# Kernel tuning notes

Hardware: AMD Instinct MI355X
Metric: run time of the kernel (lower is better)

Reference implementation:

```python
"""Hybrid diffusion / flow-matching backbone layer over latent tokens with a context prefix.

One trunk layer (DEPTH of them, stacked weights) = two adaLN-modulated residual sub-layers:
  1) parallel token-mixer branches with sigmoid-gated merge (Griffin-style):
     - branch A: multi-head latent attention (DeepSeek-V3 style low-rank q / kv, decoupled
       rotary key with 2-D axial rotary over the latent grid, QK-norm); latent queries attend
       in one softmax to all latent keys + all context keys, context queries attend to context keys.
     - branch B: FNet Fourier mixing: Re(FFT2 over (positions, group channels)) per channel group,
       context and latent as separate sequences, then a linear map.
     One combined input projection feeds both branches and their gates; one output projection.
  2) expert-choice routed SwiGLU mixture of experts (16 experts, capacity factor 2), each
     sample's latent tokens (and each sample's context tokens) routed as their own set.
Inputs:  x (BATCH, SEQ, D_MODEL), c (BATCH, D_MODEL), ctx (BATCH, CTX_LEN, D_MODEL), c_ctx (D_MODEL,)
Output:  latent stream (BATCH, SEQ, D_MODEL)
"""
import jax, jax.numpy as jnp
from jax import lax

D_MODEL = 1024
BATCH = 32
SEQ = 2048
DEPTH = 1

GRID_W = 64
CTX_LEN = 256
MLA_HEADS = 8
QK_NOPE = 64
QK_ROPE = 32
QK_DIM = QK_NOPE + QK_ROPE
V_DIM = 64
Q_LORA = 384
KV_LORA = 256
ROPE_THETA = 10000.0
Q_BLOCK = 128
F_GROUPS = 4
F_GROUP_DIM = 128
D_F = F_GROUPS * F_GROUP_DIM
OFF_Q = 0
OFF_KV = OFF_Q + Q_LORA
OFF_KPE = OFF_KV + KV_LORA
OFF_F = OFF_KPE + QK_ROPE
OFF_GA = OFF_F + D_F
OFF_GB = OFF_GA + D_MODEL
N_IN = OFF_GB + D_MODEL
N_EXPERTS = 16
D_EXPERT = 512
CAPACITY_FACTOR = 2
EPS = 1e-6


def _rms(x, g):
    xf = x.astype(jnp.float32)
    y = xf * lax.rsqrt(jnp.mean(xf * xf, axis=-1, keepdims=True) + EPS)
    return (y * g.astype(jnp.float32)).astype(x.dtype)


def _modulate(h, shift, scale):
    return h * (1.0 + scale) + shift


def _axial_tables(pos_row, pos_col, dtype):
    half = QK_ROPE // 2
    n_freq = half // 2
    inv_freq = 1.0 / (ROPE_THETA ** (jnp.arange(n_freq, dtype=jnp.float32) / n_freq))

    def tab(pos):
        ang = pos.astype(jnp.float32)[:, None] * inv_freq[None, :]
        ang = jnp.concatenate([ang, ang], axis=-1)[None, :, None, :]
        return jnp.cos(ang).astype(dtype), jnp.sin(ang).astype(dtype)

    cr, sr = tab(pos_row)
    cc, scol = tab(pos_col)
    return cr, sr, cc, scol


def _rope_axis(x, cos, sin):
    x1, x2 = jnp.split(x, 2, axis=-1)
    return x * cos + jnp.concatenate([-x2, x1], axis=-1) * sin


def _rope_2d(x, tabs):
    cr, sr, cc, scol = tabs
    xr, xc = jnp.split(x, 2, axis=-1)
    return jnp.concatenate([_rope_axis(xr, cr, sr), _rope_axis(xc, cc, scol)], axis=-1)


def _mla_qkv(p, q_a_g, kv_a_g, w_q_up, w_kv_up, q_g, k_g, tabs):
    """p: combined projection (B, T, N_IN). Returns q, k (B,T,H,QK_DIM), v (B,T,H,V_DIM)."""
    B, T, _ = p.shape
    cq = _rms(p[..., OFF_Q:OFF_KV], q_a_g)
    ckv = _rms(p[..., OFF_KV:OFF_KPE], kv_a_g)
    k_pe = p[..., OFF_KPE:OFF_F]
    q = (cq @ w_q_up).reshape(B, T, MLA_HEADS, QK_DIM)
    kv = (ckv @ w_kv_up).reshape(B, T, MLA_HEADS, QK_NOPE + V_DIM)
    k_nope, v = kv[..., :QK_NOPE], kv[..., QK_NOPE:]
    k = jnp.concatenate([k_nope, jnp.broadcast_to(k_pe[:, :, None, :], (B, T, MLA_HEADS, QK_ROPE))], axis=-1)
    q = _rms(q, q_g)
    k = _rms(k, k_g)
    if tabs is not None:
        q = jnp.concatenate([q[..., :QK_NOPE], _rope_2d(q[..., QK_NOPE:], tabs)], axis=-1)
        k = jnp.concatenate([k[..., :QK_NOPE], _rope_2d(k[..., QK_NOPE:], tabs)], axis=-1)
    return q, k, v


def _attend_dense(q, k, v):
    s = jnp.einsum('bqhd,bkhd->bhqk', q, k, preferred_element_type=jnp.float32) * (QK_DIM ** -0.5)
    pr = jax.nn.softmax(s, axis=-1).astype(v.dtype)
    return jnp.einsum('bhqk,bkhd->bqhd', pr, v)


def _attend_latent(q, k_lat, v_lat, k_ctx, v_ctx):
    """Latent queries: one softmax over all latent keys + all context keys, swept in query blocks."""
    B, T, H, _ = q.shape
    k_all = jnp.concatenate([k_lat, k_ctx], axis=1)
    v_all = jnp.concatenate([v_lat, v_ctx], axis=1)
    nb = T // Q_BLOCK
    qb = jnp.moveaxis(q.reshape(B, nb, Q_BLOCK, H, QK_DIM), 1, 0)
    o = lax.map(lambda qi: _attend_dense(qi, k_all, v_all), qb)
    return jnp.moveaxis(o, 0, 1).reshape(B, T, H * V_DIM)


def _fourier(f):
    """Re(FFT2) over (positions, channels) of each channel group; f (B, T, D_F)."""
    B, T, _ = f.shape
    fg = f.reshape(B, T, F_GROUPS, F_GROUP_DIM).astype(jnp.float32)
    y = jnp.fft.fft2(fg, axes=(1, 3), norm="ortho").real
    return y.reshape(B, T, D_F).astype(f.dtype)


def _expert_choice(h, w_r, w_g, w_u, w_d):
    """Each expert picks its top-C tokens of each sample's set; h (B, T, D)."""
    B, T, D = h.shape
    cap = (CAPACITY_FACTOR * T) // N_EXPERTS
    logits = jnp.einsum('btd,de->bte', h, w_r, preferred_element_type=jnp.float32)
    aff = jax.nn.softmax(logits, axis=-1)
    gate, idx = lax.top_k(jnp.swapaxes(aff, 1, 2), cap)
    xe = jax.vmap(lambda hb, ib: hb[ib])(h, idx)
    a = jnp.einsum('becd,edf->becf', xe, w_g)
    u = jnp.einsum('becd,edf->becf', xe, w_u)
    ye = jnp.einsum('becf,efd->becd', jax.nn.silu(a) * u, w_d) * gate[..., None].astype(h.dtype)
    return jax.vmap(lambda yb, ib: jnp.zeros((T, D), yb.dtype).at[ib.reshape(-1)].add(yb.reshape(-1, D)))(ye, idx)


def _merge(p, attn_o, four_o, w_o_attn, w_fourier, w_out):
    ga = jax.nn.sigmoid(p[..., OFF_GA:OFF_GB])
    gb = jax.nn.sigmoid(p[..., OFF_GB:N_IN])
    return (ga * (attn_o @ w_o_attn) + gb * (four_o @ w_fourier)) @ w_out


def setup_inputs(seed: int = 0) -> dict:
    key = jax.random.key(seed)
    ks = jax.random.split(key, 24)
    L, D = DEPTH, D_MODEL

    def nrm(k, shape, fan_in, mult=1.0):
        return jax.random.normal(k, shape, jnp.float32) * (mult * fan_in ** -0.5)

    def gain(k, shape):
        return 1.0 + 0.02 * jax.random.normal(k, shape, jnp.float32)

    return {
        "x": jax.random.normal(ks[0], (BATCH, SEQ, D), jnp.float32),
        "c": jax.random.normal(ks[1], (BATCH, D), jnp.float32),
        "ctx": jax.random.normal(ks[2], (BATCH, CTX_LEN, D), jnp.float32),
        "c_ctx": 0.5 * jax.random.normal(ks[3], (D,), jnp.float32),
        "w_mod": nrm(ks[4], (L, D, 6 * D), D, 0.5),
        "b_mod": 0.02 * jax.random.normal(ks[5], (L, 6 * D), jnp.float32),
        "norm1_g": gain(ks[6], (L, D)),
        "w_in": nrm(ks[7], (L, D, N_IN), D),
        "q_a_norm_g": gain(ks[8], (L, Q_LORA)),
        "kv_a_norm_g": gain(ks[9], (L, KV_LORA)),
        "w_q_up": nrm(ks[10], (L, Q_LORA, MLA_HEADS * QK_DIM), Q_LORA),
        "w_kv_up": nrm(ks[11], (L, KV_LORA, MLA_HEADS * (QK_NOPE + V_DIM)), KV_LORA),
        "q_norm_g": gain(ks[12], (L, QK_DIM)),
        "k_norm_g": gain(ks[13], (L, QK_DIM)),
        "w_o_attn": nrm(ks[14], (L, MLA_HEADS * V_DIM, D), MLA_HEADS * V_DIM),
        "w_fourier": nrm(ks[15], (L, D_F, D), D_F),
        "w_out": nrm(ks[16], (L, D, D), D),
        "norm2_g": gain(ks[17], (L, D)),
        "w_router": nrm(ks[18], (L, D, N_EXPERTS), D),
        "w_e_gate": nrm(ks[19], (L, N_EXPERTS, D, D_EXPERT), D),
        "w_e_up": nrm(ks[20], (L, N_EXPERTS, D, D_EXPERT), D),
        "w_e_down": nrm(ks[21], (L, N_EXPERTS, D_EXPERT, D), D_EXPERT),
    }


def reference(x, c, ctx, c_ctx, w_mod, b_mod, norm1_g, w_in, q_a_norm_g, kv_a_norm_g,
              w_q_up, w_kv_up, q_norm_g, k_norm_g, w_o_attn, w_fourier, w_out, norm2_g,
              w_router, w_e_gate, w_e_up, w_e_down):
    T = x.shape[1]
    rows = T // GRID_W
    pos_row = jnp.repeat(jnp.arange(rows, dtype=jnp.int32), GRID_W)
    pos_col = jnp.tile(jnp.arange(GRID_W, dtype=jnp.int32), rows)
    tabs = _axial_tables(pos_row, pos_col, x.dtype)
    s_lat = jax.nn.silu(c)
    s_ctx = jax.nn.silu(c_ctx)

    for l in range(DEPTH):
        last = l == DEPTH - 1
        mod_l = (s_lat @ w_mod[l] + b_mod[l])[:, None, :]
        mod_c = s_ctx @ w_mod[l] + b_mod[l]
        sh1, sc1, g1, sh2, sc2, g2 = jnp.split(mod_l, 6, axis=-1)
        csh1, csc1, cg1, csh2, csc2, cg2 = jnp.split(mod_c, 6, axis=-1)

        h = _modulate(_rms(x, norm1_g[l]), sh1, sc1)
        hc = _modulate(_rms(ctx, norm1_g[l]), csh1, csc1)
        p = h @ w_in[l]
        pc = hc @ w_in[l]
        mla_w = (q_a_norm_g[l], kv_a_norm_g[l], w_q_up[l], w_kv_up[l], q_norm_g[l], k_norm_g[l])
        q, k, v = _mla_qkv(p, *mla_w, tabs)
        qc, kc, vc = _mla_qkv(pc, *mla_w, None)
        attn_lat = _attend_latent(q, k, v, kc, vc)
        four_lat = _fourier(p[..., OFF_F:OFF_GA])
        x = x + g1 * _merge(p, attn_lat, four_lat, w_o_attn[l], w_fourier[l], w_out[l])

        if not last:
            B = ctx.shape[0]
            attn_ctx = _attend_dense(qc, kc, vc).reshape(B, CTX_LEN, MLA_HEADS * V_DIM)
            four_ctx = _fourier(pc[..., OFF_F:OFF_GA])
            ctx = ctx + cg1 * _merge(pc, attn_ctx, four_ctx, w_o_attn[l], w_fourier[l], w_out[l])

        moe_w = (w_router[l], w_e_gate[l], w_e_up[l], w_e_down[l])
        h2 = _modulate(_rms(x, norm2_g[l]), sh2, sc2)
        x = x + g2 * _expert_choice(h2, *moe_w)
        if not last:
            hc2 = _modulate(_rms(ctx, norm2_g[l]), csh2, csc2)
            ctx = ctx + cg2 * _expert_choice(hc2, *moe_w)
    return x
```

## Files before the change

kernel.hip:

```cpp
#include <hip/hip_runtime.h>
#include <hip/hip_cooperative_groups.h>
#include <cstdio>
#include <cstring>
#include <cstdint>
namespace cg = cooperative_groups;

#define DI __device__ __forceinline__
typedef unsigned short bf16_t;
typedef short bf16x8 __attribute__((ext_vector_type(8)));
typedef float f32x16 __attribute__((ext_vector_type(16)));
#define MFMA(a, b, c) __builtin_amdgcn_mfma_f32_32x32x16_bf16((a), (b), (c), 0, 0, 0)

constexpr int NB = 32, SEQ = 2048, DM = 1024, NT = NB * SEQ, CTXL = 256, NC = NB * CTXL;
constexpr int NH = 8, QKD = 96, VD = 64, QL = 384, KVL = 256, NKEY = SEQ + CTXL;
constexpr int N_IN = 3232, NINP = 3328;
constexpr int NE = 16, DE = 512, CAP = 256;
constexpr float EPS = 1e-6f;
constexpr int LDQKV = 672, LDCKV = 288;
constexpr int NTH = 512, NWV = 8;
constexpr int SMEM_BYTES = 147456;

struct TJob {
  const float* src; bf16_t* dst; const float* scale;
  int K, ldS, n_off, n_cnt, dst_row0, mode, batch, tiles_n, tile_start, pad0;
  long src_bstride, dst_bstride;
};
constexpr int NJOBS = 10;

struct Params {
  const float *x, *c, *ctx, *c_ctx, *w_mod, *b_mod, *norm1_g, *q_norm_g, *k_norm_g, *norm2_g, *w_router;
  float* out;
  bf16_t *WinT, *WqT, *WkvT, *WoT, *WfT, *WoutT, *WguT, *WdT, *chanT, *posM;
  float *ropeTab, *mod;
  bf16_t *h, *pqkv, *pckv, *pf, *pg, *Q, *K, *Vt, *attn_o, *ABt, *four_o, *m, *h2, *hmid;
  float *aff, *gate;
  int* idx;
  int* inv;
  bf16_t* Y;
  bf16_t* x1b;
  TJob jobs[NJOBS];
  int n_ttiles, pad1;
};

typedef float f32x2v __attribute__((ext_vector_type(2)));
typedef __bf16 bf16x2v __attribute__((ext_vector_type(2)));
DI unsigned pk_bf16(float lo, float hi) { f32x2v v = {lo, hi}; bf16x2v b = __builtin_convertvector(v, bf16x2v); return __builtin_bit_cast(unsigned, b); }
DI int tid_() { int t = threadIdx.x; asm volatile("" : "+v"(t)); return t; }
DI float bf_lo(unsigned u) { return __uint_as_float(u << 16); }
DI float bf_hi(unsigned u) { return __uint_as_float(u & 0xffff0000u); }
DI bf16_t f2bf(float f) { return (bf16_t)(pk_bf16(f, 0.f) & 0xffffu); }
DI float sigmoidf_(float x) { return 1.f / (1.f + __expf(-x)); }
DI int crow(int i, int hh) { return (i & 3) + 8 * (i >> 2) + 4 * hh; }
DI float wave_sum(float v) {
#pragma unroll
  for (int o = 32; o >= 1; o >>= 1) v += __shfl_xor(v, o);
  return v;
}
DI f32x16 zero16() { f32x16 z;
#pragma unroll
  for (int i = 0; i < 16; ++i) z[i] = 0.f; return z; }
DI void wait_vm0() { asm volatile("s_waitcnt vmcnt(0)" ::: "memory"); }
DI void wait_lgkm0() { asm volatile("s_waitcnt lgkmcnt(0)" ::: "memory"); }
DI void bar_() { __builtin_amdgcn_s_barrier(); }
DI void lds_sync() { wait_lgkm0(); bar_(); }
#define GLDS(gp, lp) __builtin_amdgcn_global_load_lds((const unsigned*)(gp), (__attribute__((address_space(3))) unsigned*)(lp), 16, 0, 0)
#define SB_ __builtin_amdgcn_sched_barrier(0)

constexpr int EPI_OFF = 65536;
template <int TM, int TN, int WM, int WN, bool SUMSQ, int NST, class AF, class BF, class AFN, class BFN>
DI void gemm8x(f32x16 (&acc)[TM][TN], AF arow, BF brow, int K, char* smem, float& sumsq, bool pre, bool hasNext, AFN arowN, BFN browN) {
  constexpr int RA = 32 * TM * WM, RB = 32 * TN * WN;
  constexpr int LDR = 128, STAGE = (RA + RB) * LDR;
  static_assert(WM * WN == NWV, "waves");
  static_assert(NST * STAGE <= SMEM_BYTES, "smem");
  static_assert(NST == 2 || (NST == 3 && RA == 256 && RB == 128), "3-stage ring: 6 loads per thread per stage assumed");
  static_assert(RA <= 256 && RB <= 256 && RA % 32 == 0 && RB % 32 == 0, "shape");
  const int t = tid_(), lane = t & 63, w = t >> 6, r = lane & 31, hh = lane >> 5;
  const int wm = w % WM, wn = w / WM;
  const int row0 = t >> 3;
  const int c = (t & 7) ^ ((row0 >> 1) & 7);
  const bool a0v = row0 < RA, a1v = row0 + 64 < RA, a2v = row0 + 128 < RA, a3v = row0 + 192 < RA;
  const bool b0v = row0 < RB, b1v = row0 + 64 < RB, b2v = row0 + 128 < RB, b3v = row0 + 192 < RB;
  const bf16_t* pa0 = arow(a0v ? row0 : 0) + c * 8;
  const bf16_t* pa1 = arow(a1v ? row0 + 64 : 0) + c * 8;
  const bf16_t* pa2 = arow(a2v ? row0 + 128 : 0) + c * 8;
  const bf16_t* pa3 = arow(a3v ? row0 + 192 : 0) + c * 8;
  const bf16_t* pb0 = brow(b0v ? row0 : 0) + c * 8;
  const bf16_t* pb1 = brow(b1v ? row0 + 64 : 0) + c * 8;
  const bf16_t* pb2 = brow(b2v ? row0 + 128 : 0) + c * 8;
  const bf16_t* pb3 = brow(b3v ? row0 + 192 : 0) + c * 8;
  if (!pre) {
    char* l_ = smem + t * 16; char* m_ = l_ + RA * LDR;
    if (a0v) GLDS(pa0, l_); if (a1v) GLDS(pa1, l_ + 8192); if (a2v) GLDS(pa2, l_ + 16384); if (a3v) GLDS(pa3, l_ + 24576);
    if (b0v) GLDS(pb0, m_); if (b1v) GLDS(pb1, m_ + 8192); if (b2v) GLDS(pb2, m_ + 16384); if (b3v) GLDS(pb3, m_ + 24576);
  }
  if (NST == 3) {
    char* l_ = smem + STAGE + t * 16; char* m_ = l_ + RA * LDR;
    GLDS(pa0 + 64, l_); GLDS(pa1 + 64, l_ + 8192); GLDS(pa2 + 64, l_ + 16384); GLDS(pa3 + 64, l_ + 24576);
    GLDS(pb0 + 64, m_); GLDS(pb1 + 64, m_ + 8192);
    asm volatile("s_waitcnt vmcnt(6)" ::: "memory");
  } else wait_vm0();
  bar_();
  const int nk = K >> 6;
  const int sw = (r >> 1) & 7;
  const int aoff = (wm * TM * 32 + r) * LDR, boff = RA * LDR + (wn * TN * 32 + r) * LDR;
  auto compute = [&](const char* cur, char* nxt, bool issue, const bf16_t* q0, const bf16_t* q1, const bf16_t* q2, const bf16_t* q3,
                     const bf16_t* s0, const bf16_t* s1, const bf16_t* s2, const bf16_t* s3) {
    const char* As = cur + aoff;
    const char* Bs = cur + boff;
    char* l_ = nxt + t * 16; char* m_ = l_ + RA * LDR;
    bf16x8 a0[TM], b0[TN], a1[TM], b1[TN];
#define LOADF(A_, B_, ks) do { const int po_ = (((ks) * 2 + hh) ^ sw) * 16; \
      _Pragma("unroll") for (int tm = 0; tm < TM; ++tm) A_[tm] = *(const bf16x8*)(As + tm * 32 * LDR + po_); \
      _Pragma("unroll") for (int tn = 0; tn < TN; ++tn) B_[tn] = *(const bf16x8*)(Bs + tn * 32 * LDR + po_); } while (0)
#define MMF(A_, B_) do { if (SUMSQ) { uint4 u = __builtin_bit_cast(uint4, B_[0]); \
        float e0 = bf_lo(u.x), e1 = bf_hi(u.x), e2 = bf_lo(u.y), e3 = bf_hi(u.y), e4 = bf_lo(u.z), e5 = bf_hi(u.z), e6 = bf_lo(u.w), e7 = bf_hi(u.w); \
        sumsq += e0 * e0 + e1 * e1 + e2 * e2 + e3 * e3 + e4 * e4 + e5 * e5 + e6 * e6 + e7 * e7; } \
      _Pragma("unroll") for (int tm = 0; tm < TM; ++tm) _Pragma("unroll") for (int tn = 0; tn < TN; ++tn) acc[tm][tn] = MFMA(A_[tm], B_[tn], acc[tm][tn]); } while (0)
    LOADF(a0, b0, 0);
    LOADF(a1, b1, 1);
    SB_;
    if (issue) { if (a0v) GLDS(q0, l_); if (a1v) GLDS(q1, l_ + 8192); }
    SB_;
    __builtin_amdgcn_s_setprio(1);
    MMF(a0, b0);
    LOADF(a0, b0, 2);
    SB_;
    if (issue) { if (a2v) GLDS(q2, l_ + 16384); if (a3v) GLDS(q3, l_ + 24576); }
    SB_;
    MMF(a1, b1);
    LOADF(a1, b1, 3);
    SB_;
    if (issue) { if (b0v) GLDS(s0, m_); if (b1v) GLDS(s1, m_ + 8192); }
    SB_;
    MMF(a0, b0);
    SB_;
    if (issue) { if (b2v) GLDS(s2, m_ + 16384); if (b3v) GLDS(s3, m_ + 24576); }
    SB_;
    MMF(a1, b1);
    __builtin_amdgcn_s_setprio(0);
  };
  int sc_ = 0;
  for (int kt = 0; kt < nk - 1; ++kt) {
    SB_;
    if (NST == 2) {
      const int ko = (kt + 1) * 64;
      compute(smem + (kt & 1) * STAGE, smem + ((kt + 1) & 1) * STAGE, true, pa0 + ko, pa1 + ko, pa2 + ko, pa3 + ko, pb0 + ko, pb1 + ko, pb2 + ko, pb3 + ko);
      SB_;
      wait_vm0(); bar_();
    } else {
      const int ko = (kt + 2) * 64; const bool iss = kt + 2 < nk;
      const int sn = (sc_ == 0) ? 2 : sc_ - 1;
      compute(smem + sc_ * STAGE, smem + sn * STAGE, iss, pa0 + ko, pa1 + ko, pa2 + ko, pa3 + ko, pb0 + ko, pb1 + ko, pb2 + ko, pb3 + ko);
      SB_;
      if (iss) asm volatile("s_waitcnt vmcnt(6)" ::: "memory"); else wait_vm0();
      bar_();
      sc_ = (sc_ == 2) ? 0 : sc_ + 1;
    }
  }
  if (NST == 3) {
    SB_;
    compute(smem + sc_ * STAGE, smem, false, pa0, pa0, pa0, pa0, pa0, pa0, pa0, pa0);
    SB_;
    lds_sync();
  } else {
    const bf16_t *q0 = pa0, *q1 = pa0, *q2 = pa0, *q3 = pa0, *s0 = pa0, *s1 = pa0, *s2 = pa0, *s3 = pa0;
    if (hasNext) {
      q0 = arowN(a0v ? row0 : 0) + c * 8; q1 = arowN(a1v ? row0 + 64 : 0) + c * 8; q2 = arowN(a2v ? row0 + 128 : 0) + c * 8; q3 = arowN(a3v ? row0 + 192 : 0) + c * 8;
      s0 = browN(b0v ? row0 : 0) + c * 8; s1 = browN(b1v ? row0 + 64 : 0) + c * 8; s2 = browN(b2v ? row0 + 128 : 0) + c * 8; s3 = browN(b3v ? row0 + 192 : 0) + c * 8;
    }
    SB_;
    compute(smem + ((nk - 1) & 1) * STAGE, smem, hasNext, q0, q1, q2, q3, s0, s1, s2, s3);
    SB_;
    lds_sync();
  }
}
template <int TM, int TN, int WM, int WN, bool SUMSQ, class AF, class BF>
DI void gemm8(f32x16 (&acc)[TM][TN], AF arow, BF brow, int K, char* smem, float& sumsq) {
  gemm8x<TM, TN, WM, WN, SUMSQ, 2>(acc, arow, brow, K, smem, sumsq, false, false, arow, brow);
}
template <class AF, class BF>
DI void gemm8s3(f32x16 (&acc)[2][2], AF arow, BF brow, int K, char* smem) {
  float dummy = 0.f;
  gemm8x<2, 2, 4, 2, false, 3>(acc, arow, brow, K, smem, dummy, false, false, arow, brow);
}
template <int TM, int WM, int WN, int TNSEL, class F>
DI void stage_half(const f32x16 (&acc)[TM][2], char* tile, int pitch, F f) {
  const int t = tid_(), lane = t & 63, w = t >> 6, r = lane & 31, hh = lane >> 5;
  const int wm = w % WM, wn = w / WM;
#pragma unroll
  for (int tm = 0; tm < TM; ++tm) {
    char* d = tile + (wn * 32 + r) * pitch + (wm * TM * 32 + tm * 32 + 4 * hh) * 2;
#pragma unroll
    for (int q = 0; q < 4; ++q) {
      const f32x16& a = acc[tm][TNSEL];
      uint2 o; o.x = pk_bf16(f(a[4 * q]), f(a[4 * q + 1])); o.y = pk_bf16(f(a[4 * q + 2]), f(a[4 * q + 3]));
      *(uint2*)(d + 16 * q) = o;
    }
  }
}

template <int TM, int TN, int WM, int WN, class F>
DI void stage_tile(const f32x16 (&acc)[TM][TN], char* tile, int pitch, F f) {
  const int t = tid_(), lane = t & 63, w = t >> 6, r = lane & 31, hh = lane >> 5;
  const int wm = w % WM, wn = w / WM;
#pragma unroll
  for (int tm = 0; tm < TM; ++tm)
#pragma unroll
    for (int tn = 0; tn < TN; ++tn) {
      char* d = tile + (wn * TN * 32 + tn * 32 + r) * pitch + (wm * TM * 32 + tm * 32 + 4 * hh) * 2;
#pragma unroll
      for (int q = 0; q < 4; ++q) {
        uint2 o; o.x = pk_bf16(f(acc[tm][tn][4 * q]), f(acc[tm][tn][4 * q + 1])); o.y = pk_bf16(f(acc[tm][tn][4 * q + 2]), f(acc[tm][tn][4 * q + 3]));
        *(uint2*)(d + 16 * q) = o;
      }
    }
}
template <class RF>
DI void copy_tile(const char* tile, int pitch, int rows, int lch, RF dst, int ch0, int ch1) {
  const int t = tid_();
  const int total = rows << lch;
  for (int id = t; id < total; id += NTH) {
    const int row = id >> lch, ch = id & ((1 << lch) - 1);
    if (ch >= ch0 && ch < ch1) *(uint4*)(dst(row) + ch * 8) = *(const uint4*)(tile + row * pitch + ch * 16);
  }
}

struct TTile { const float* src; const float* scale; bf16_t* dst; int K, ldS, n0, n_cnt, k0, dst_row0, mode; };
DI TTile ttile_decode(const Params& p, int u) {
  int jb = 0;
#pragma unroll 1
  for (int q = 1; q < NJOBS; ++q) if (u >= p.jobs[q].tile_start) jb = q;
  const TJob& j = p.jobs[jb];
  const int tile = u - j.tile_start;
  const int tpb = (j.K >> 6) * j.tiles_n;
  const int bi = tile / tpb, rem = tile % tpb;
  const int kt = rem / j.tiles_n, ntile = rem % j.tiles_n;
  TTile tt;
  tt.src = j.src + (size_t)bi * j.src_bstride + j.n_off; tt.scale = j.scale; tt.dst = j.dst + (size_t)bi * j.dst_bstride;
  tt.K = j.K; tt.ldS = j.ldS; tt.n0 = ntile * 64; tt.n_cnt = j.n_cnt; tt.k0 = kt * 64; tt.dst_row0 = j.dst_row0; tt.mode = j.mode;
  return tt;
}
DI void ttile_load(const TTile& tt, int t, float (&v)[8]) {
  const int nn = t & 63, kq = t >> 6;
  const bool nvalid = (tt.n0 + nn) < tt.n_cnt;
#pragma unroll
  for (int i = 0; i < 8; ++i) {
    const int kk = kq + 8 * i;
    float x = 0.f;
    if (nvalid) { x = tt.src[(size_t)(tt.k0 + kk) * tt.ldS + tt.n0 + nn]; if (tt.scale) x *= tt.scale[tt.k0 + kk]; }
    v[i] = x;
  }
}
DI void ttile_store(const TTile& tt, int t, const float (&v)[8], char* smem) {
  bf16_t* T = (bf16_t*)smem;
  const int nn = t & 63, kq = t >> 6;
#pragma unroll
  for (int i = 0; i < 8; ++i) T[nn * 66 + kq + 8 * i] = f2bf(v[i]);
  __syncthreads();
  const int n = t >> 3, part = t & 7;
  if (tt.n0 + n < tt.n_cnt) {
    const unsigned* tp = (const unsigned*)(T + n * 66 + part * 8);
    uint4 o0; o0.x = tp[0]; o0.y = tp[1]; o0.z = tp[2]; o0.w = tp[3];
    const int f = tt.n0 + n;
    int drow;
    if (tt.mode == 0) drow = tt.dst_row0 + f;
    else drow = (f >> 7) * 256 + ((f >> 6) & 1) * 128 + (((f >> 5) & 1) * 2 + (tt.mode == 2 ? 1 : 0)) * 32 + (f & 31);
    *(uint4*)(tt.dst + (size_t)drow * tt.K + tt.k0 + part * 8) = o0;
  }
  __syncthreads();
}

DI void mod_item(const Params& p, int it, char* smem) {
  const int t = tid_(), cgi = t & 15, kg = t >> 4;
  const int j0 = it * 16;
  float* Ssm = (float*)smem;
  float* red = (float*)(smem + 33 * 128 * 4);
  float acc[33];
#pragma unroll
  for (int r = 0; r < 33; ++r) acc[r] = 0.f;
  const float* wp = p.w_mod + (size_t)(kg * 4) * 6144 + j0 + cgi;
  float n0 = wp[0], n1 = wp[6144], n2 = wp[2 * 6144], n3 = wp[3 * 6144];
#pragma unroll 1
  for (int kc = 0; kc < 8; ++kc) {
    __syncthreads();
    for (int idx = t; idx < 33 * 128; idx += NTH) {
      const int r = idx >> 7, kk = idx & 127;
      float v = (r < 32) ? p.c[r * DM + kc * 128 + kk] : p.c_ctx[kc * 128 + kk];
      Ssm[idx] = v * sigmoidf_(v);
    }
    const float w0 = n0, w1 = n1, w2 = n2, w3 = n3;
    if (kc < 7) { const float* wq = wp + (size_t)(kc + 1) * 128 * 6144; n0 = wq[0]; n1 = wq[6144]; n2 = wq[2 * 6144]; n3 = wq[3 * 6144]; }
    __syncthreads();
#pragma unroll
    for (int r = 0; r < 33; ++r) {
      const float4 s = *(const float4*)(Ssm + r * 128 + kg * 4);
      acc[r] += s.x * w0 + s.y * w1 + s.z * w2 + s.w * w3;
    }
  }
  __syncthreads();
#pragma unroll
  for (int r = 0; r < 33; ++r) red[(kg * 33 + r) * 16 + cgi] = acc[r];
  __syncthreads();
  for (int idx = t; idx < 33 * 16; idx += NTH) {
    const int r = idx >> 4, cc = idx & 15;
    float s = 0.f;
#pragma unroll
    for (int g = 0; g < 32; ++g) s += red[(g * 33 + r) * 16 + cc];
    p.mod[r * 6144 + j0 + cc] = s + p.b_mod[j0 + cc];
  }
}

DI void phase0(const Params& p, char* smem) {
  const int t = tid_();
  const int nMod = 384;
  const int nPos = 288;
  const int nMisc = 3;
  const int nT = p.n_ttiles;
  const int total = nMod + nPos + nMisc;
  float* ctab = (float*)(smem + 98304);
  for (int j = t; j < 2048; j += NTH) ctab[j] = cospif((float)j * (1.f / 1024.f));
  __syncthreads();
  for (int it = blockIdx.x; it < total; it += gridDim.x) {
    if (it < nMod) { mod_item(p, it, smem); continue; }
    int u = it - nMod;
    if (u < nPos) {
      for (int e = t; e < 8 * 256; e += NTH) {
        const int R = u * 8 + (e >> 8), c8 = (e & 255) * 8;
        const int part = R >= 1152 ? 1 : 0, k = R - part * 1152;
        float v[8];
#pragma unroll
        for (int q = 0; q < 8; ++q) {
          const int tt = c8 + q;
          v[q] = (k > 1024) ? 0.f : (part ? ctab[(k * tt - 512) & 2047] : ctab[(k * tt) & 2047]);
        }
        uint4 o; o.x = pk_bf16(v[0], v[1]); o.y = pk_bf16(v[2], v[3]); o.z = pk_bf16(v[4], v[5]); o.w = pk_bf16(v[6], v[7]);
        *(uint4*)(p.posM + (size_t)R * 2048 + c8) = o;
      }
      continue;
    }
    u -= nPos;
    if (u == 0) {
      for (int e = t; e < 256 * 128; e += NTH) {
        const int m2 = e >> 7, cc = e & 127, mm = m2 & 127;
        float v = (m2 < 128) ? ctab[(mm * cc * 16) & 2047] : ctab[(mm * cc * 16 - 512) & 2047];
        p.chanT[e] = f2bf(v);
      }
    } else if (u == 1) {
      for (int e = t; e < 64 * 8; e += NTH) {
        const int pos = e >> 3, jf = e & 7;
        const float inv = 1.0f / powf(10000.0f, (float)jf / 8.0f);
        const float ang = (float)pos * inv;
        p.ropeTab[e * 2 + 0] = cosf(ang);
        p.ropeTab[e * 2 + 1] = sinf(ang);
      }
    } else {
      uint4 z; z.x = z.y = z.z = z.w = 0u;
      uint4* dp = (uint4*)(p.WinT + (size_t)672 * DM);
      for (int e = t; e < 96 * DM / 8; e += NTH) dp[e] = z;
    }
  }
  __syncthreads();
  {
    const int G = gridDim.x;
    int u = (int)((blockIdx.x + 128u) % (unsigned)G);
    float vn[8];
    TTile tn_ = ttile_decode(p, u < nT ? u : 0);
    if (u < nT) ttile_load(tn_, t, vn);
    for (; u < nT; u += G) {
      const TTile tc = tn_;
      float vc[8];
#pragma unroll
      for (int i = 0; i < 8; ++i) vc[i] = vn[i];
      if (u + G < nT) { tn_ = ttile_decode(p, u + G); ttile_load(tn_, t, vn); }
      ttile_store(tc, t, vc, smem);
    }
  }
}

DI void phase1(const Params& p) {
  const int t_ = tid_(); const int lane = t_ & 63, w = t_ >> 6;
  const int gw = blockIdx.x * NWV + w, nw = gridDim.x * NWV;
  for (int R0 = gw; R0 < NT + NC; R0 += 2 * nw) {
    const int R1 = R0 + nw; const bool has1 = R1 < NT + NC;
    const float* src0 = (R0 < NT) ? p.x + (size_t)R0 * DM : p.ctx + (size_t)(R0 - NT) * DM;
    const float* src1 = has1 ? ((R1 < NT) ? p.x + (size_t)R1 * DM : p.ctx + (size_t)(R1 - NT) * DM) : src0;
    const float* md0 = p.mod + ((R0 < NT) ? (R0 >> 11) : 32) * 6144;
    const float* md1 = p.mod + ((has1 && R1 < NT) ? (R1 >> 11) : 32) * 6144;
    float4 v0[4], v1[4]; float s0 = 0.f, s1 = 0.f;
#pragma unroll
    for (int i = 0; i < 4; ++i) { v0[i] = *(const float4*)(src0 + lane * 4 + 256 * i); v1[i] = *(const float4*)(src1 + lane * 4 + 256 * i); }
#pragma unroll
    for (int i = 0; i < 4; ++i) { s0 += v0[i].x * v0[i].x + v0[i].y * v0[i].y + v0[i].z * v0[i].z + v0[i].w * v0[i].w; s1 += v1[i].x * v1[i].x + v1[i].y * v1[i].y + v1[i].z * v1[i].z + v1[i].w * v1[i].w; }
    s0 = wave_sum(s0); s1 = wave_sum(s1);
    const float r0 = rsqrtf(s0 * (1.f / DM) + EPS), r1 = rsqrtf(s1 * (1.f / DM) + EPS);
#pragma unroll
    for (int i = 0; i < 4; ++i) {
      const int d = lane * 4 + 256 * i;
      const float4 g = *(const float4*)(p.norm1_g + d);
      {
        const float4 sh = *(const float4*)(md0 + d), sc = *(const float4*)(md0 + 1024 + d);
        uint2 o; o.x = pk_bf16(v0[i].x * r0 * g.x * (1.f + sc.x) + sh.x, v0[i].y * r0 * g.y * (1.f + sc.y) + sh.y);
        o.y = pk_bf16(v0[i].z * r0 * g.z * (1.f + sc.z) + sh.z, v0[i].w * r0 * g.w * (1.f + sc.w) + sh.w);
        *(uint2*)(p.h + (size_t)R0 * DM + d) = o;
      }
      if (has1) {
        const float4 sh = *(const float4*)(md1 + d), sc = *(const float4*)(md1 + 1024 + d);
        uint2 o; o.x = pk_bf16(v1[i].x * r1 * g.x * (1.f + sc.x) + sh.x, v1[i].y * r1 * g.y * (1.f + sc.y) + sh.y);
        o.y = pk_bf16(v1[i].z * r1 * g.z * (1.f + sc.z) + sh.z, v1[i].w * r1 * g.w * (1.f + sc.w) + sh.w);
        *(uint2*)(p.h + (size_t)R1 * DM + d) = o;
      }
    }
  }
}

DI void phase2(const Params& p, char* smem) {
  const int xcd = blockIdx.x & 7, jl = blockIdx.x >> 3, nl = gridDim.x >> 3;
  auto decode = [&](int L, int& tokTile, int& ft) {
    if (L < 416) { const int tg = L / 104, rem = L % 104; ft = rem >> 3; tokTile = xcd * 32 + tg * 8 + (rem & 7); }
    else { const int u = L - 416; tokTile = 256 + xcd * 4 + (u >> 1); ft = 1 + (u & 1); }
  };
  bool pre = false;
  for (int L = jl; L < 416 + 8; L += nl) {
    int tokTile, ft, tokTileN = 0, ftN = 0;
    decode(L, tokTile, ft);
    const bool lat = L < 416;
    const int Ln = L + nl; const bool hasNext = Ln < 416 + 8;
    if (hasNext) decode(Ln, tokTileN, ftN);
    f32x16 acc[4][2];
#pragma unroll
    for (int a = 0; a < 4; ++a)
#pragma unroll
      for (int b = 0; b < 2; ++b) acc[a][b] = zero16();
    const bf16_t* Ab = p.WinT + (size_t)ft * 256 * DM;
    const bf16_t* Bb = p.h + (size_t)tokTile * 256 * DM;
    const bf16_t* AbN = p.WinT + (size_t)ftN * 256 * DM;
    const bf16_t* BbN = p.h + (size_t)tokTileN * 256 * DM;
    float dummy = 0.f;
    gemm8x<4, 2, 2, 4, false, 2>(acc, [&](int row) { return Ab + (size_t)row * DM; }, [&](int row) { return Bb + (size_t)row * DM; }, DM, smem, dummy,
                              pre, hasNext, [&](int row) { return AbN + (size_t)row * DM; }, [&](int row) { return BbN + (size_t)row * DM; });
    pre = hasNext;
    char* tile = smem + EPI_OFF;
    bf16_t* base; int ld, c0 = 0, c1 = 32;
    if (lat) {
      const size_t tok0 = (size_t)tokTile * 256;
      if (ft < 3) { base = p.pqkv + tok0 * LDQKV + ft * 256; ld = LDQKV; if (ft == 2) c1 = 20; }
      else if (ft < 5) { base = p.pf + tok0 * 512 + (ft - 3) * 256; ld = 512; }
      else { base = p.pg + tok0 * 2048 + (ft - 5) * 256; ld = 2048; }
    } else {
      const size_t ct0 = (size_t)(tokTile - 256) * 256;
      base = p.pckv + ct0 * LDCKV + ft * 256 - 384; ld = LDCKV;
      if (ft == 1) c0 = 16; else c1 = 20;
    }
    if (ft >= 5) stage_half<4, 2, 4, 0>(acc, tile, 528, [](float v) { return sigmoidf_(v); });
    else stage_half<4, 2, 4, 0>(acc, tile, 528, [](float v) { return v; });
    lds_sync();
    copy_tile(tile, 528, 128, 5, [&](int rl) { return base + (size_t)((rl >> 5) * 64 + (rl & 31)) * ld; }, c0, c1);
    lds_sync();
    if (ft >= 5) stage_half<4, 2, 4, 1>(acc, tile, 528, [](float v) { return sigmoidf_(v); });
    else stage_half<4, 2, 4, 1>(acc, tile, 528, [](float v) { return v; });
    lds_sync();
    copy_tile(tile, 528, 128, 5, [&](int rl) { return base + (size_t)((rl >> 5) * 64 + 32 + (rl & 31)) * ld; }, c0, c1);
  }
}

DI void rope_pair(float& x1, float& x2, const float* tab) { const float c = tab[0], s = tab[1]; const float a = x1 * c - x2 * s, b = x2 * c + x1 * s; x1 = a; x2 = b; }

DI void phase3(const Params& p, char* smem) {
  const int t = tid_(), lane = t & 63, w = t >> 6, r = lane & 31, hh = lane >> 5;
  const int nKV = 288, nQ = 256, nCh = 128;
  const int xcd = blockIdx.x & 7, jl = blockIdx.x >> 3, nl = gridDim.x >> 3;
  for (int it = jl; it < nKV + nQ + nCh; it += nl) {
    if (it < nKV) {
      const int tl_ = it >> 3, hd = it & 7;
      const bool lat = tl_ < 32;
      const bf16_t* Bb; int ldb; const bf16_t* kpeb;
      int b, key0;
      if (lat) { const int tokTile = xcd * 32 + tl_; Bb = p.pqkv + (size_t)tokTile * 256 * LDQKV + QL; ldb = LDQKV; kpeb = p.pqkv + (size_t)tokTile * 256 * LDQKV + 640; b = tokTile >> 3; key0 = (tokTile & 7) * 256; }
      else { const int ct = xcd * 4 + (tl_ - 32); Bb = p.pckv + (size_t)ct * 256 * LDCKV; ldb = LDCKV; kpeb = Bb + 256; b = ct; key0 = SEQ; }
      const bf16_t* Ab = p.WkvT + (size_t)hd * 128 * KVL;
      f32x16 acc[4][1];
#pragma unroll
      for (int a = 0; a < 4; ++a) acc[a][0] = zero16();
      float sumsq = 0.f;
      gemm8<4, 1, 1, 8, true>(acc, [&](int row) { return Ab + (size_t)row * KVL; }, [&](int row) { return Bb + (size_t)row * ldb; }, KVL, smem, sumsq);
      sumsq += __shfl_xor(sumsq, 32);
      const float ra = rsqrtf(sumsq * (1.f / KVL) + EPS);
      const int tl = w * 32 + r;
      const int key = key0 + tl;
      float kp[16];
#pragma unroll
      for (int q = 0; q < 4; ++q) {
        const uint2 u = *(const uint2*)(kpeb + (size_t)tl * ldb + 8 * q + 4 * hh);
        kp[4 * q + 0] = bf_lo(u.x); kp[4 * q + 1] = bf_hi(u.x); kp[4 * q + 2] = bf_lo(u.y); kp[4 * q + 3] = bf_hi(u.y);
      }
      float ss = 0.f;
#pragma unroll
      for (int tm = 0; tm < 4; ++tm)
#pragma unroll
        for (int i = 0; i < 16; ++i) { const float v = acc[tm][0][i] * ra; acc[tm][0][i] = v; if (tm < 2) ss += v * v; }
#pragma unroll
      for (int i = 0; i < 16; ++i) ss += kp[i] * kp[i];
      ss += __shfl_xor(ss, 32);
      const float rk = rsqrtf(ss * (1.f / QKD) + EPS);
#pragma unroll
      for (int i = 0; i < 16; ++i) kp[i] *= rk * p.k_norm_g[64 + crow(i, hh)];
      if (lat) {
        const int pos = key;
        const float* tr = p.ropeTab + ((pos >> 6) * 8 + 4 * hh) * 2;
        const float* tc = p.ropeTab + ((pos & 63) * 8 + 4 * hh) * 2;
#pragma unroll
        for (int i = 0; i < 4; ++i) { rope_pair(kp[i], kp[i + 4], tr + 2 * i); rope_pair(kp[8 + i], kp[12 + i], tc + 2 * i); }
      }
      {
        char* kt_ = smem; char* vt_ = smem + 256 * 208;
        char* kd = kt_ + tl * 208;
#pragma unroll
        for (int tm = 0; tm < 2; ++tm)
#pragma unroll
          for (int q = 0; q < 4; ++q) {
            const int f = tm * 32 + 8 * q + 4 * hh;
            const float4 g = *(const float4*)(p.k_norm_g + f);
            uint2 o; o.x = pk_bf16(acc[tm][0][4 * q] * rk * g.x, acc[tm][0][4 * q + 1] * rk * g.y); o.y = pk_bf16(acc[tm][0][4 * q + 2] * rk * g.z, acc[tm][0][4 * q + 3] * rk * g.w);
            *(uint2*)(kd + f * 2) = o;
          }
#pragma unroll
        for (int q = 0; q < 4; ++q) {
          uint2 o; o.x = pk_bf16(kp[4 * q], kp[4 * q + 1]); o.y = pk_bf16(kp[4 * q + 2], kp[4 * q + 3]);
          *(uint2*)(kd + (64 + 8 * q + 4 * hh) * 2) = o;
// ... 579 lines not shown
    for (int bit = 30; bit >= 0; --bit) {
      const unsigned cand = thr | (1u << bit);
      int cnt = 0;
#pragma unroll
      for (int q = 0; q < 32; ++q) cnt += __popcll(__ballot(u[q] >= cand));
      if (cnt >= CAP) thr = cand;
    }
    int ngt = 0;
#pragma unroll
    for (int q = 0; q < 32; ++q) ngt += __popcll(__ballot(u[q] > thr));
    int cgt = 0, ceq = 0;
    int* io = p.idx + pr * CAP; float* go = p.gate + pr * CAP;
    int* iv = p.inv + (size_t)pr * SEQ;
#pragma unroll
    for (int q = 0; q < 32; ++q) {
      const bool gt = u[q] > thr, eq = u[q] == thr;
      const unsigned long long mg = __ballot(gt), me = __ballot(eq);
      const unsigned long long below = (1ull << lane) - 1ull;
      int myslot = -1;
      if (gt) { const int s = cgt + __popcll(mg & below); io[s] = q * 64 + lane; go[s] = __uint_as_float(u[q]); myslot = s; }
      if (eq) { const int s = ngt + ceq + __popcll(me & below); if (s < CAP) { io[s] = q * 64 + lane; go[s] = __uint_as_float(u[q]); myslot = s; } }
      iv[q * 64 + lane] = myslot;
      cgt += __popcll(mg); ceq += __popcll(me);
    }
  }
}

DI void phase9(const Params& p, char* smem) {
  const int t = tid_(), lane = t & 63, w = t >> 6, r = lane & 31, hh = lane >> 5;
  const int wm = w & 1, wn = w >> 1;
  const int xcd = blockIdx.x & 7, jl = blockIdx.x >> 3, nl = gridDim.x >> 3;
  auto decode = [&](int L, int& e, int& ft, int& b) { e = xcd * 2 + (L >> 7); const int rem = L & 127; ft = (rem >> 3) & 3; b = (rem >> 5) * 8 + (rem & 7); };
  bool pre = false;
  for (int L = jl; L < 256; L += nl) {
    int e, ft, b, eN = 0, ftN = 0, bN = 0;
    decode(L, e, ft, b);
    const int Ln = L + nl; const bool hasNext = Ln < 256;
    if (hasNext) decode(Ln, eN, ftN, bN);
    const int be = b * NE + e;
    const bf16_t* Ab = p.WguT + ((size_t)e * 1024 + ft * 256) * DM;
    const int* ib = p.idx + be * CAP;
    const bf16_t* hb = p.h2 + (size_t)b * SEQ * DM;
    const bf16_t* AbN = p.WguT + ((size_t)eN * 1024 + ftN * 256) * DM;
    const int* ibN = p.idx + (bN * NE + eN) * CAP;
    const bf16_t* hbN = p.h2 + (size_t)bN * SEQ * DM;
    f32x16 acc[4][2];
#pragma unroll
    for (int a = 0; a < 4; ++a)
#pragma unroll
      for (int c = 0; c < 2; ++c) acc[a][c] = zero16();
    float dummy = 0.f;
    gemm8x<4, 2, 2, 4, false, 2>(acc, [&](int row) { return Ab + (size_t)row * DM; }, [&](int row) { return hb + (size_t)ib[row] * DM; }, DM, smem, dummy,
                              pre, hasNext, [&](int row) { return AbN + (size_t)row * DM; }, [&](int row) { return hbN + (size_t)ibN[row] * DM; });
    pre = hasNext;
    char* tile = smem + EPI_OFF;
#pragma unroll
    for (int tn = 0; tn < 2; ++tn)
#pragma unroll
      for (int pr = 0; pr < 2; ++pr) {
        char* d = tile + (wn * 64 + tn * 32 + r) * 272 + (wm * 64 + pr * 32 + 4 * hh) * 2;
#pragma unroll
        for (int q = 0; q < 4; ++q) {
          float v[4];
#pragma unroll
          for (int j = 0; j < 4; ++j) { const float g = acc[2 * pr][tn][4 * q + j], uu = acc[2 * pr + 1][tn][4 * q + j]; v[j] = g * sigmoidf_(g) * uu; }
          uint2 ou; ou.x = pk_bf16(v[0], v[1]); ou.y = pk_bf16(v[2], v[3]);
          *(uint2*)(d + 16 * q) = ou;
        }
      }
    lds_sync();
    bf16_t* hd_ = p.hmid + (size_t)be * CAP * DE + ft * 128;
    copy_tile(tile, 272, 256, 4, [&](int row) { return hd_ + (size_t)row * DE; }, 0, 16);
  }
}

DI void phase10(const Params& p, char* smem) {
  const int xcd = blockIdx.x & 7, jl = blockIdx.x >> 3, nl = gridDim.x >> 3;
  for (int L = jl; L < 512; L += nl) {
    const int e = xcd * 2 + (L >> 8), rem = L & 255, nt = (rem >> 3) & 3, st = (rem >> 5) & 1, b = (rem >> 6) * 8 + (rem & 7);
    const int be = b * NE + e;
    const bf16_t* Hb = p.hmid + ((size_t)be * CAP + st * 128) * DE;
    const bf16_t* Wb = p.WdT + ((size_t)e * DM + nt * 256) * DE;
    f32x16 acc[2][2];
#pragma unroll
    for (int a = 0; a < 2; ++a)
#pragma unroll
      for (int c = 0; c < 2; ++c) acc[a][c] = zero16();
    gemm8s3(acc, [&](int row) { return Wb + (size_t)row * DE; }, [&](int row) { return Hb + (size_t)row * DE; }, DE, smem);
    stage_tile<2, 2, 4, 2>(acc, smem, 528, [](float v) { return v; });
    lds_sync();
    bf16_t* yb = p.Y + ((size_t)be * CAP + st * 128) * DM + nt * 256;
    copy_tile(smem, 528, 128, 5, [&](int row) { return yb + (size_t)row * DM; }, 0, 32);
    lds_sync();
  }
}

DI void phase11(const Params& p) {
  const int t_ = tid_(); const int lane = t_ & 63, w = t_ >> 6;
  const int gw = blockIdx.x * NWV + w, nw = gridDim.x * NWV;
  auto slotOf = [&](int R) { return (lane < NE && R < NT) ? p.inv[((size_t)((R >> 11) * NE + lane)) * SEQ + (R & 2047)] : -1; };
  int nslot = slotOf(gw);
  uint2 nx[4];
  {
    const bf16_t* xs = p.x1b + (size_t)(gw < NT ? gw : 0) * DM + lane * 4;
#pragma unroll
    for (int i = 0; i < 4; ++i) nx[i] = *(const uint2*)(xs + 256 * i);
  }
  for (int R = gw; R < NT; R += nw) {
    const int b = R >> 11;
    const int myslot = nslot;
    uint2 xu[4];
#pragma unroll
    for (int i = 0; i < 4; ++i) xu[i] = nx[i];
    {
      const int Rn = R + nw;
      nslot = slotOf(Rn);
      const bf16_t* xs = p.x1b + (size_t)(Rn < NT ? Rn : 0) * DM + lane * 4;
#pragma unroll
      for (int i = 0; i < 4; ++i) nx[i] = *(const uint2*)(xs + 256 * i);
    }
    unsigned long long mask = __ballot(myslot >= 0);
    float4 a[4];
#pragma unroll
    for (int i = 0; i < 4; ++i) a[i] = make_float4(0.f, 0.f, 0.f, 0.f);
    while (mask) {
      const int e = __ffsll((long long)mask) - 1; mask &= mask - 1ull;
      const int slot = __shfl(myslot, e);
      const float g = p.gate[(b * NE + e) * CAP + slot];
      const bf16_t* y = p.Y + ((size_t)(b * NE + e) * CAP + slot) * DM + lane * 4;
#pragma unroll
      for (int i = 0; i < 4; ++i) {
        const uint2 u = *(const uint2*)(y + 256 * i);
        a[i].x += g * bf_lo(u.x); a[i].y += g * bf_hi(u.x); a[i].z += g * bf_lo(u.y); a[i].w += g * bf_hi(u.y);
      }
    }
    const float* g2 = p.mod + b * 6144 + 5120;
    float* o = p.out + (size_t)R * DM;
#pragma unroll
    for (int i = 0; i < 4; ++i) {
      const int d = lane * 4 + 256 * i;
      const float4 gv = *(const float4*)(g2 + d);
      *(float4*)(o + d) = make_float4(bf_lo(xu[i].x) + gv.x * a[i].x, bf_hi(xu[i].x) + gv.y * a[i].y, bf_lo(xu[i].y) + gv.z * a[i].z, bf_hi(xu[i].y) + gv.w * a[i].w);
    }
  }
}

__global__ void __launch_bounds__(NTH, 2) mega_kernel(Params p) {
  cg::grid_group grid = cg::this_grid();
  __shared__ __attribute__((aligned(16))) char smem[SMEM_BYTES];
#ifndef REPMASK
#define REPMASK 0
#endif
#define RUNPH(k, call) for (int rep_ = 0; rep_ < (((REPMASK) >> (k)) & 1) + 1; ++rep_) { call; grid.sync(); }
  RUNPH(0, phase0(p, smem))
  RUNPH(1, phase1(p))
  RUNPH(2, phase2(p, smem))
  RUNPH(3, phase3(p, smem))
  RUNPH(4, phase4(p, smem))
  RUNPH(5, phase5(p, smem))
  RUNPH(6, phase6(p, smem))
  RUNPH(7, phase7(p, smem))
  RUNPH(8, phase8(p))
  RUNPH(9, phase9(p, smem))
  RUNPH(10, phase10(p, smem))
  phase11(p);
}

static inline size_t align_up(size_t v, size_t a) { return (v + a - 1) / a * a; }

extern "C" void kernel_launch(void* const* d_in, const int* in_sizes, int n_in,
                              void* d_out, int out_size, void* d_ws, size_t ws_size,
                              hipStream_t stream) {
  static int grid_blocks = 0;
  if (!grid_blocks) {
    int dev = 0, cus = 0, per_cu = 0;
    (void)hipGetDevice(&dev);
    (void)hipDeviceGetAttribute(&cus, hipDeviceAttributeMultiprocessorCount, dev);
    (void)hipOccupancyMaxActiveBlocksPerMultiprocessor(&per_cu, mega_kernel, NTH, 0);
    if (per_cu > 1) per_cu = 1;
    if (per_cu < 1) per_cu = 1;
    grid_blocks = (cus * per_cu) & ~7;
    if (grid_blocks < 8) grid_blocks = 8;
  }
  Params p;
  memset(&p, 0, sizeof(p));
  p.x = (const float*)d_in[0]; p.c = (const float*)d_in[1]; p.ctx = (const float*)d_in[2]; p.c_ctx = (const float*)d_in[3];
  p.w_mod = (const float*)d_in[4]; p.b_mod = (const float*)d_in[5]; p.norm1_g = (const float*)d_in[6];
  const float* w_in = (const float*)d_in[7];
  const float* q_a_g = (const float*)d_in[8];
  const float* kv_a_g = (const float*)d_in[9];
  const float* w_q_up = (const float*)d_in[10];
  const float* w_kv_up = (const float*)d_in[11];
  p.q_norm_g = (const float*)d_in[12]; p.k_norm_g = (const float*)d_in[13];
  const float* w_o_attn = (const float*)d_in[14];
  const float* w_fourier = (const float*)d_in[15];
  const float* w_out = (const float*)d_in[16];
  p.norm2_g = (const float*)d_in[17]; p.w_router = (const float*)d_in[18];
  const float* w_e_gate = (const float*)d_in[19];
  const float* w_e_up = (const float*)d_in[20];
  const float* w_e_down = (const float*)d_in[21];
  p.out = (float*)d_out;

  char* base = (char*)d_ws; size_t off = 0;
  auto alloc = [&](size_t bytes) { char* q = base + off; off = align_up(off + bytes, 256); return q; };
  p.WinT = (bf16_t*)alloc((size_t)NINP * DM * 2);
  p.WqT = (bf16_t*)alloc((size_t)768 * QL * 2);
  p.WkvT = (bf16_t*)alloc((size_t)1024 * KVL * 2);
  p.WoT = (bf16_t*)alloc((size_t)DM * 512 * 2);
  p.WfT = (bf16_t*)alloc((size_t)DM * 512 * 2);
  p.WoutT = (bf16_t*)alloc((size_t)DM * DM * 2);
  p.WguT = (bf16_t*)alloc((size_t)NE * 1024 * DM * 2);
  p.WdT = (bf16_t*)alloc((size_t)NE * DM * DE * 2);
  p.chanT = (bf16_t*)alloc((size_t)256 * 128 * 2);
  p.posM = (bf16_t*)alloc((size_t)2 * 1152 * 2048 * 2);
  p.ropeTab = (float*)alloc(64 * 8 * 2 * 4);
  p.mod = (float*)alloc(33 * 6144 * 4);
  p.aff = (float*)alloc((size_t)NB * NE * SEQ * 4);
  p.gate = (float*)alloc((size_t)NB * NE * CAP * 4);
  p.idx = (int*)alloc((size_t)NB * NE * CAP * 4);
  p.inv = (int*)alloc((size_t)NB * NE * SEQ * 4);
  p.pckv = (bf16_t*)alloc((size_t)NC * LDCKV * 2 + 4096);
  char* regA = alloc((size_t)(NT + NC) * DM * 2);
  p.h = (bf16_t*)regA; p.ABt = (bf16_t*)regA; p.h2 = (bf16_t*)regA;
  char* regB1 = alloc((size_t)NT * LDQKV * 2);
  p.pqkv = (bf16_t*)regB1; p.attn_o = (bf16_t*)regB1;
  char* regB2 = alloc((size_t)NT * 512 * 2);
  p.pf = (bf16_t*)regB2; p.four_o = (bf16_t*)regB2;
  p.x1b = (bf16_t*)regB1;
  if ((size_t)(regB2 - regB1) + (size_t)NT * 512 * 2 < (size_t)NT * DM * 2) { fprintf(stderr, "x1b does not fit\n"); return; }
  p.pg = (bf16_t*)alloc((size_t)NT * 2048 * 2);
  p.Y = p.pg;
  const size_t szQ = (size_t)NB * NH * SEQ * QKD * 2, szK = (size_t)NB * NH * NKEY * QKD * 2, szV = (size_t)NB * NH * VD * NKEY * 2;
  char* regC = alloc(szQ + szK + szV + 1024);
  p.Q = (bf16_t*)regC; p.K = (bf16_t*)(regC + align_up(szQ, 256)); p.Vt = (bf16_t*)(regC + align_up(szQ, 256) + align_up(szK, 256));
  p.m = (bf16_t*)regC; p.hmid = (bf16_t*)(regC + (size_t)NT * DM * 2);
  if (off > ws_size) { fprintf(stderr, "workspace too small: need %zu have %zu\n", off, ws_size); return; }

  int ts = 0;
  auto job = [&](int i, const float* src, bf16_t* dst, const float* scale, int K, int ldS, int n_off, int n_cnt, int dst_row0, int mode, int batch, long sbs, long dbs) {
    TJob& j = p.jobs[i];
    j.src = src; j.dst = dst; j.scale = scale; j.K = K; j.ldS = ldS; j.n_off = n_off; j.n_cnt = n_cnt; j.dst_row0 = dst_row0; j.mode = mode; j.batch = batch;
    j.tiles_n = (n_cnt + 63) / 64; j.tile_start = ts; j.src_bstride = sbs; j.dst_bstride = dbs;
    ts += batch * (K / 64) * j.tiles_n;
  };
  job(0, w_e_gate, p.WguT, nullptr, DM, DE, 0, DE, 0, 1, NE, (long)DM * DE, (long)1024 * DM);
  job(1, w_e_up, p.WguT, nullptr, DM, DE, 0, DE, 0, 2, NE, (long)DM * DE, (long)1024 * DM);
  job(2, w_e_down, p.WdT, nullptr, DE, DM, 0, DM, 0, 0, NE, (long)DE * DM, (long)DM * DE);
  job(3, w_in, p.WinT, nullptr, DM, N_IN, 0, 672, 0, 0, 1, 0, 0);
  job(4, w_in, p.WinT, nullptr, DM, N_IN, 672, 2560, 768, 0, 1, 0, 0);
  job(5, w_q_up, p.WqT, q_a_g, QL, 768, 0, 768, 0, 0, 1, 0, 0);
  job(6, w_kv_up, p.WkvT, kv_a_g, KVL, 1024, 0, 1024, 0, 0, 1, 0, 0);
  job(7, w_o_attn, p.WoT, nullptr, 512, DM, 0, DM, 0, 0, 1, 0, 0);
  job(8, w_fourier, p.WfT, nullptr, 512, DM, 0, DM, 0, 0, 1, 0, 0);
  job(9, w_out, p.WoutT, nullptr, DM, DM, 0, DM, 0, 0, 1, 0, 0);
  p.n_ttiles = ts;

  void* args[] = {&p};
  hipError_t e = hipLaunchCooperativeKernel((void*)mega_kernel, dim3(grid_blocks), dim3(NTH), args, 0, stream);
  if (e != hipSuccess) fprintf(stderr, "cooperative launch failed: %s (grid %d)\n", hipGetErrorString(e), grid_blocks);
}
```

Before: 3.247 ms.

## Replace phase0/phase1 grid barrier with modulation counter and overlap weight transposes

Splits phase0 into modulation/table work (0a) and weight-transpose work (0b). Blocks signal completion of each modulation item through an atomic counter, and phase1 (RMS norm plus modulate) waits only on that counter rather than on a full grid.sync. The weight transposes now run after phase1, before a single grid sync. This removes one grid barrier and lets the normalization pass start before the transposes finish, at the cost of a spin-wait, an extra memset launch, and dropping the REPMASK repeat hooks for these phases.

```diff
diff --git a/kernel.hip b/kernel.hip
--- a/kernel.hip
+++ b/kernel.hip
@@ -37,6 +37,7 @@
   int* idx;
   int* inv;
   bf16_t* Y;
+  unsigned* modctr;
   bf16_t* x1b;
   TJob jobs[NJOBS];
   int n_ttiles, pad1;
@@ -311,19 +312,19 @@
   }
 }
 
-DI void phase0(const Params& p, char* smem) {
+DI void phase0a(const Params& p, char* smem) {
   const int t = tid_();
-  const int nMod = 384;
-  const int nPos = 288;
-  const int nMisc = 3;
-  const int nT = p.n_ttiles;
-  const int total = nMod + nPos + nMisc;
+  const int nMod = 384, nPos = 288, nMisc = 3;
+  for (int it = blockIdx.x; it < nMod; it += gridDim.x) {
+    mod_item(p, it, smem);
+    __syncthreads();
+    if (t == 0) { __threadfence(); atomicAdd(p.modctr, 1u); }
+  }
   float* ctab = (float*)(smem + 98304);
+  __syncthreads();
   for (int j = t; j < 2048; j += NTH) ctab[j] = cospif((float)j * (1.f / 1024.f));
   __syncthreads();
-  for (int it = blockIdx.x; it < total; it += gridDim.x) {
-    if (it < nMod) { mod_item(p, it, smem); continue; }
-    int u = it - nMod;
+  for (int u = blockIdx.x; u < nPos + nMisc; u += gridDim.x) {
     if (u < nPos) {
       for (int e = t; e < 8 * 256; e += NTH) {
         const int R = u * 8 + (e >> 8), c8 = (e & 255) * 8;
@@ -339,14 +340,14 @@
       }
       continue;
     }
-    u -= nPos;
-    if (u == 0) {
+    const int m_ = u - nPos;
+    if (m_ == 0) {
       for (int e = t; e < 256 * 128; e += NTH) {
         const int m2 = e >> 7, cc = e & 127, mm = m2 & 127;
         float v = (m2 < 128) ? ctab[(mm * cc * 16) & 2047] : ctab[(mm * cc * 16 - 512) & 2047];
         p.chanT[e] = f2bf(v);
       }
-    } else if (u == 1) {
+    } else if (m_ == 1) {
       for (int e = t; e < 64 * 8; e += NTH) {
         const int pos = e >> 3, jf = e & 7;
         const float inv = 1.0f / powf(10000.0f, (float)jf / 8.0f);
@@ -360,21 +361,30 @@
       for (int e = t; e < 96 * DM / 8; e += NTH) dp[e] = z;
     }
   }
+}
+DI void wait_mod(const Params& p) {
+  if (threadIdx.x == 0) {
+    while (__hip_atomic_load(p.modctr, __ATOMIC_RELAXED, __HIP_MEMORY_SCOPE_AGENT) < 384u) __builtin_amdgcn_s_sleep(8);
+    __threadfence();
+  }
   __syncthreads();
-  {
-    const int G = gridDim.x;
-    int u = (int)((blockIdx.x + 128u) % (unsigned)G);
-    float vn[8];
-    TTile tn_ = ttile_decode(p, u < nT ? u : 0);
-    if (u < nT) ttile_load(tn_, t, vn);
-    for (; u < nT; u += G) {
-      const TTile tc = tn_;
-      float vc[8];
-#pragma unroll
-      for (int i = 0; i < 8; ++i) vc[i] = vn[i];
-      if (u + G < nT) { tn_ = ttile_decode(p, u + G); ttile_load(tn_, t, vn); }
-      ttile_store(tc, t, vc, smem);
-    }
+}
+DI void phase0b(const Params& p, char* smem) {
+  const int t = tid_();
+  const int nT = p.n_ttiles;
+  __syncthreads();
+  const int G = gridDim.x;
+  int u = blockIdx.x;
+  float vn[8];
+  TTile tn_ = ttile_decode(p, u < nT ? u : 0);
+  if (u < nT) ttile_load(tn_, t, vn);
+  for (; u < nT; u += G) {
+    const TTile tc = tn_;
+    float vc[8];
+#pragma unroll
+    for (int i = 0; i < 8; ++i) vc[i] = vn[i];
+    if (u + G < nT) { tn_ = ttile_decode(p, u + G); ttile_load(tn_, t, vn); }
+    ttile_store(tc, t, vc, smem);
   }
 }
 
@@ -1260,8 +1270,11 @@
 #define REPMASK 0
 #endif
 #define RUNPH(k, call) for (int rep_ = 0; rep_ < (((REPMASK) >> (k)) & 1) + 1; ++rep_) { call; grid.sync(); }
-  RUNPH(0, phase0(p, smem))
-  RUNPH(1, phase1(p))
+  phase0a(p, smem);
+  wait_mod(p);
+  phase1(p);
+  phase0b(p, smem);
+  grid.sync();
   RUNPH(2, phase2(p, smem))
   RUNPH(3, phase3(p, smem))
   RUNPH(4, phase4(p, smem))
@@ -1327,6 +1340,7 @@
   p.gate = (float*)alloc((size_t)NB * NE * CAP * 4);
   p.idx = (int*)alloc((size_t)NB * NE * CAP * 4);
   p.inv = (int*)alloc((size_t)NB * NE * SEQ * 4);
+  p.modctr = (unsigned*)alloc(256);
   p.pckv = (bf16_t*)alloc((size_t)NC * LDCKV * 2 + 4096);
   char* regA = alloc((size_t)(NT + NC) * DM * 2);
   p.h = (bf16_t*)regA; p.ABt = (bf16_t*)regA; p.h2 = (bf16_t*)regA;
@@ -1363,6 +1377,7 @@
   job(9, w_out, p.WoutT, nullptr, DM, DM, 0, DM, 0, 0, 1, 0, 0);
   p.n_ttiles = ts;
 
+  (void)hipMemsetAsync(p.modctr, 0, 256, stream);
   void* args[] = {&p};
   hipError_t e = hipLaunchCooperativeKernel((void*)mega_kernel, dim3(grid_blocks), dim3(NTH), args, 0, stream);
   if (e != hipSuccess) fprintf(stderr, "cooperative launch failed: %s (grid %d)\n", hipGetErrorString(e), grid_blocks);
```

New measurement: 3.229 ms. About the same (-0.6%).
